# Kernel tuning notes

Hardware: AMD Instinct MI355X
Metric: run time of the kernel (lower is better)

Reference implementation:

```python
"""Hybrid decoder trunk: 2 layers of a macaron block with parallel head-group token mixing.

Each layer (pre-RMSNorm everywhere, plain residual adds):
  x = x + 1/2 * SwiGLU_1(RMSNorm(x))
  h = RMSNorm(x); z = h @ W_in  (one combined projection, columns split among 4 mixers)
     A: short gated conv       y_A = B * conv3(C * x~)            (4 channel groups, 256 ch)
     B: chunked spatial gating y_B = u * (tril(W_s) LN(v) + b)    (4 heads x 64, chunks of 128)
     C: Conformer conv module  y_C = swish(LN(dwconv31(GLU(z_C)))) (4 channel groups, 256 ch)
     D: multi-scale pooling    y_D = scale * groupwise_linear(avgpool_k(w) - w), k in {2,4,8,16}
  x = x + concat(y_A, y_B, y_C, y_D) @ W_out
  x = x + CrossAttn_4heads(RMSNorm(x), RMSNorm(mem))
  x = x + 1/2 * SwiGLU_2(RMSNorm(x))
Final RMSNorm.
Inputs: x (BATCH, SEQ, D_MODEL), mem (BATCH, N_MEM, D_MODEL), per-layer weights stacked on a leading DEPTH axis.
Output: (BATCH, SEQ, D_MODEL).
"""
import math
import jax, jax.numpy as jnp
from jax import lax

D_MODEL = 1024
BATCH = 4
SEQ = 4096
DEPTH = 2

N_MIXERS = 4
MIXER_WIDTH = D_MODEL // N_MIXERS
D_MIX = N_MIXERS * MIXER_WIDTH
GROUPS_PER_MIXER = 4
GROUP_DIM = MIXER_WIDTH // GROUPS_PER_MIXER
D_IN_PROJ = 8 * MIXER_WIDTH
SCONV_K = 3
SGU_CHUNK = 128
CCONV_K = 31
POOL_WINDOWS = (2, 4, 8, 16)
N_XATTN_HEADS = 4
XATTN_HEAD_DIM = D_MODEL // N_XATTN_HEADS
N_MEM = 256
D_FF = 2816
EPS = 1e-6


def rmsnorm(x, g):
    xf = x.astype(jnp.float32)
    y = xf * lax.rsqrt(jnp.mean(xf * xf, axis=-1, keepdims=True) + EPS)
    return (y * g.astype(jnp.float32)).astype(x.dtype)


def layernorm(x, g, b=None):
    xf = x.astype(jnp.float32)
    mu = jnp.mean(xf, axis=-1, keepdims=True)
    var = jnp.mean(jnp.square(xf - mu), axis=-1, keepdims=True)
    y = (xf - mu) * lax.rsqrt(var + EPS) * g.astype(jnp.float32)
    if b is not None:
        y = y + b.astype(jnp.float32)
    return y.astype(x.dtype)


def swiglu_ffn(h, w_in, w_out):
    g, u = jnp.split(h @ w_in, 2, axis=-1)
    return (jax.nn.silu(g) * u) @ w_out


def causal_depthwise_conv(x, w):
    k = w.shape[0]
    return lax.conv_general_dilated(
        x, w[:, None, :].astype(x.dtype), window_strides=(1,), padding=((k - 1, 0),),
        dimension_numbers=("NWC", "WIO", "NWC"), feature_group_count=x.shape[-1])


def mixer_short_conv(bg, cg, xt, conv_w):
    return bg * causal_depthwise_conv(cg * xt, conv_w)


def mixer_spatial_gating(u, v, norm_g, w_s, b_s):
    bsz, s, _ = v.shape
    vn = layernorm(v, norm_g)
    vr = vn.reshape(bsz, s // SGU_CHUNK, SGU_CHUNK, GROUPS_PER_MIXER, GROUP_DIM)
    w_causal = jnp.tril(w_s)
    mixed = jnp.einsum("hts,bcshd->bcthd", w_causal.astype(vr.dtype), vr)
    mixed = mixed + b_s.T[None, None, :, :, None].astype(vr.dtype)
    return u * mixed.reshape(bsz, s, MIXER_WIDTH)


def mixer_conformer_conv(a, g, conv_w, ln_g, ln_b):
    y = a * jax.nn.sigmoid(g)
    y = causal_depthwise_conv(y, conv_w)
    y = layernorm(y, ln_g, ln_b)
    return jax.nn.silu(y)


def mixer_multiscale_pool(w, pool_w, pool_scale):
    bsz, s, _ = w.shape
    wf = w.astype(jnp.float32)
    cs = jnp.cumsum(wf, axis=1)
    pos = jnp.arange(s, dtype=jnp.int32)
    outs = []
    for gi, k in enumerate(POOL_WINDOWS):
        sl = slice(gi * GROUP_DIM, (gi + 1) * GROUP_DIM)
        csg = cs[:, :, sl]
        shifted = jnp.pad(csg, ((0, 0), (k, 0), (0, 0)))[:, :s]
        count = jnp.minimum(pos + 1, k).astype(jnp.float32)[None, :, None]
        outs.append((csg - shifted) / count - wf[:, :, sl])
    pooled = jnp.stack(outs, axis=2).astype(w.dtype)
    y = jnp.einsum("bsgc,gcd->bsgd", pooled, pool_w)
    return y.reshape(bsz, s, MIXER_WIDTH) * pool_scale


def cross_attention(h, m, wq, wkv, wo):
    bsz, s, _ = h.shape
    q = (h @ wq).reshape(bsz, s, N_XATTN_HEADS, XATTN_HEAD_DIM)
    k, v = jnp.split(m @ wkv, 2, axis=-1)
    k = k.reshape(bsz, N_MEM, N_XATTN_HEADS, XATTN_HEAD_DIM)
    v = v.reshape(bsz, N_MEM, N_XATTN_HEADS, XATTN_HEAD_DIM)
    scores = jnp.einsum("bshd,bmhd->bhsm", q, k).astype(jnp.float32) / math.sqrt(XATTN_HEAD_DIM)
    p = jax.nn.softmax(scores, axis=-1).astype(v.dtype)
    o = jnp.einsum("bhsm,bmhd->bshd", p, v).reshape(bsz, s, D_MODEL)
    return o @ wo


def setup_inputs(seed: int = 0) -> dict:
    key = jax.random.key(seed)
    ks = iter(jax.random.split(key, 32))
    L, D, W = DEPTH, D_MODEL, MIXER_WIDTH

    def nrm(shape, fan_in):
        return jax.random.normal(next(ks), shape, jnp.float32) * (fan_in ** -0.5)

    def gain(shape):
        return 1.0 + 0.02 * jax.random.normal(next(ks), shape, jnp.float32)

    def small(shape):
        return 0.02 * jax.random.normal(next(ks), shape, jnp.float32)

    return {
        "x": jax.random.normal(next(ks), (BATCH, SEQ, D), jnp.float32),
        "mem": jax.random.normal(next(ks), (BATCH, N_MEM, D), jnp.float32),
        "norm_ffn1": gain((L, D)),
        "ffn1_w_in": nrm((L, D, 2 * D_FF), D),
        "ffn1_w_out": nrm((L, D_FF, D), D_FF),
        "norm_mix": gain((L, D)),
        "mix_w_in": nrm((L, D, D_IN_PROJ), D),
        "sconv_w": nrm((L, SCONV_K, W), SCONV_K),
        "sgu_norm_g": gain((L, W)),
        "sgu_w": nrm((L, GROUPS_PER_MIXER, SGU_CHUNK, SGU_CHUNK), SGU_CHUNK),
        "sgu_b": gain((L, GROUPS_PER_MIXER, SGU_CHUNK)),
        "cconv_w": nrm((L, CCONV_K, W), CCONV_K),
        "cconv_ln_g": gain((L, W)),
        "cconv_ln_b": small((L, W)),
        "pool_w": nrm((L, len(POOL_WINDOWS), GROUP_DIM, GROUP_DIM), GROUP_DIM),
        "pool_scale": gain((L, W)),
        "mix_w_out": nrm((L, D_MIX, D), D_MIX),
        "norm_xattn": gain((L, D)),
        "norm_mem": gain((L, D)),
        "xattn_wq": nrm((L, D, D), D),
        "xattn_wkv": nrm((L, D, 2 * D), D),
        "xattn_wo": nrm((L, D, D), D),
        "norm_ffn2": gain((L, D)),
        "ffn2_w_in": nrm((L, D, 2 * D_FF), D),
        "ffn2_w_out": nrm((L, D_FF, D), D_FF),
        "norm_final": gain((D,)),
    }


def reference(x, mem, norm_ffn1, ffn1_w_in, ffn1_w_out, norm_mix, mix_w_in, sconv_w,
              sgu_norm_g, sgu_w, sgu_b, cconv_w, cconv_ln_g, cconv_ln_b, pool_w, pool_scale,
              mix_w_out, norm_xattn, norm_mem, xattn_wq, xattn_wkv, xattn_wo,
              norm_ffn2, ffn2_w_in, ffn2_w_out, norm_final):
    W = MIXER_WIDTH
    split_points = [W, 2 * W, 3 * W, 4 * W, 5 * W, 6 * W, 7 * W]
    for l in range(DEPTH):
        x = x + 0.5 * swiglu_ffn(rmsnorm(x, norm_ffn1[l]), ffn1_w_in[l], ffn1_w_out[l])

        h = rmsnorm(x, norm_mix[l])
        z = h @ mix_w_in[l]
        a_b, a_c, a_x, b_u, b_v, c_a, c_g, d_w = jnp.split(z, split_points, axis=-1)
        y_a = mixer_short_conv(a_b, a_c, a_x, sconv_w[l])
        y_b = mixer_spatial_gating(b_u, b_v, sgu_norm_g[l], sgu_w[l], sgu_b[l])
        y_c = mixer_conformer_conv(c_a, c_g, cconv_w[l], cconv_ln_g[l], cconv_ln_b[l])
        y_d = mixer_multiscale_pool(d_w, pool_w[l], pool_scale[l])
        y = jnp.concatenate([y_a, y_b, y_c, y_d], axis=-1)
        x = x + y @ mix_w_out[l]

        x = x + cross_attention(rmsnorm(x, norm_xattn[l]), rmsnorm(mem, norm_mem[l]),
                                xattn_wq[l], xattn_wkv[l], xattn_wo[l])

        x = x + 0.5 * swiglu_ffn(rmsnorm(x, norm_ffn2[l]), ffn2_w_in[l], ffn2_w_out[l])
    return rmsnorm(x, norm_final)
```

## Files before the change

### kernel.hip

```cpp
#include <hip/hip_runtime.h>
#include <hip/hip_cooperative_groups.h>
#include <cstdio>
#include <cstdint>
namespace cg = cooperative_groups;
namespace pg8 {
#define PG8_LAS __attribute__((address_space(3)))
typedef unsigned short bf16_t;
typedef short bf16x8 __attribute__((ext_vector_type(8)));
typedef float f32x4 __attribute__((ext_vector_type(4)));
typedef float f32x2 __attribute__((ext_vector_type(2)));
typedef unsigned u32x4 __attribute__((ext_vector_type(4)));
typedef unsigned u32x2 __attribute__((ext_vector_type(2)));
constexpr int LDR = 3072;
constexpr int BM = 256, BK = 64, HALF = 128, HTB = HALF * BK * 2, STAGE_BYTES = 8 * HTB, NXCD = 8, WGM = 8;

__host__ __device__ __forceinline__ int lds_byte(int r, int c) { const int st = (r >> 4) * 2 + (c >> 5), rr = r & 15, cc = c & 31, ob = rr * 64 + cc * 2; return st * 1024 + (ob ^ (((ob >> 9) & 1) << 5)); }
__host__ __device__ __forceinline__ void stage_rc(int b, int& R, int& C) { const int st = b / 1024, sb = b % 1024, swz = sb ^ (((sb >> 9) & 1) << 5); R = (st >> 1) * 16 + swz / 64; C = (st & 1) * 32 + (swz % 64) / 2; }
__host__ __device__ __forceinline__ int perm32(int rho) { const int n = rho >> 4, i = rho & 15; return 8 * (i >> 2) + 4 * n + (i & 3); }

struct Unit { int pm, pn; };
struct Gemm { const bf16_t* A; const bf16_t* Bt; int lda, ldb, K; long a_pm, a_pn, b_pn, b_pb, b_pm; };
__device__ __forceinline__ Gemm plain_gemm(const bf16_t* A, const bf16_t* Bt, int K) { Gemm g; g.A = A; g.Bt = Bt; g.lda = K; g.ldb = K; g.K = K; g.a_pm = 256L * K; g.a_pn = 0; g.b_pn = 256L * K; g.b_pb = 0; g.b_pm = 0; return g; }

struct StaticOrder {
// ... 230 lines not shown
        if constexpr (!Epi::AFTER_DRAIN) { E(acc, cur, wr, wc, fr, fq, lds + STAGE_BYTES, tid); }
        if (!has_next) break;
#pragma unroll
        for (int a = 0; a < 2; ++a)
#pragma unroll
            for (int b = 0; b < 2; ++b)
#pragma unroll
                for (int m = 0; m < 4; ++m)
#pragma unroll
                    for (int n = 0; n < 2; ++n) acc[a][b][m][n] = (f32x4){0.f, 0.f, 0.f, 0.f};
        cur = nxt; cA = nA; cB = nB; ++ui;
        if constexpr (ALIGN_EPI) { if (wr == 1) PG8_BAR; }
    }
    PG8_WAIT_V(0);
    if constexpr (!ALIGN_EPI) { if (wr == 0) PG8_BAR; }
    PG8_BAR;
    if constexpr (Epi::AFTER_DRAIN) { E.fused(acc, cur, wr, wc, fr, fq, lds, wid, lane); }
#undef PG8_SA
#undef PG8_SB
#undef PG8_STAGE
#undef PG8_LDA
#undef PG8_LDB
#undef PG8_MMA
#undef PG8_WAIT_V
#undef PG8_WAIT_L
#undef PG8_BAR
#undef PG8_SCHED
#undef PG8_APTR
#undef PG8_BPTR
}
}

#ifndef PROBE_MASK
#define PROBE_MASK 0
#endif
#ifndef PROBE_K2
#define PROBE_K2 0
#endif
#ifndef PROBE_EPI
#define PROBE_EPI 0
#endif
namespace mk {
using pg8::bf16_t; using pg8::bf16x8; using pg8::f32x4; using pg8::f32x2; using pg8::u32x4; using pg8::u32x2; using pg8::cvt_pk_bf16;
#define LAS __attribute__((address_space(3)))
constexpr int NWAVES = 8, NTHR = 512;
constexpr int D = 1024, BATCH = 4, SEQ = 4096, M = BATCH * SEQ, DFF = 2816, DZ = 2048, NMEM = 256;
constexpr int LDS_BYTES = 147456, RING_BYTES = 131072;
constexpr size_t MiB = 1u << 20;
constexpr size_t WS_CTL = 0, WS_SS = 1 * MiB, WS_MEMN = 2 * MiB, WS_KB = 6 * MiB, WS_VT = 10 * MiB, WS_W = 14 * MiB, WS_XB = 108 * MiB, WS_R = 140 * MiB, WS_VWO = 236 * MiB, WS_KQ = 244 * MiB, WS_END = 252 * MiB;
constexpr size_t W_LAYER = 47 * MiB;
constexpr size_t W_1IN = 0, W_1OUT = 11 * MiB, W_MIXIN = 16 * MiB + MiB / 2, W_MIXOUT = 20 * MiB + MiB / 2, W_Q = 22 * MiB + MiB / 2, W_KV = 24 * MiB + MiB / 2, W_O = 28 * MiB + MiB / 2,
                 W_2IN = 30 * MiB + MiB / 2, W_2OUT = 41 * MiB + MiB / 2;
constexpr int LDR = pg8::LDR, ZS = LDR, YS = LDR;
constexpr int CW_G2 = 12288;
constexpr int NPH = 24;
constexpr float QSCALE = 1.4426950408889634f / 16.0f;

struct Args { const float* in[26]; float* out; unsigned char* ws; int ph_lo, ph_hi; };

__device__ __forceinline__ float wave_sum(float v) {
#pragma unroll
    for (int o = 1; o < 64; o <<= 1) v += __shfl_xor(v, o);
    return v;
}
__device__ __forceinline__ float bf_lo(unsigned u) { return __uint_as_float(u << 16); }
__device__ __forceinline__ float bf_hi(unsigned u) { return __uint_as_float(u & 0xffff0000u); }
#define LDS_WAIT() asm volatile("s_waitcnt lgkmcnt(0)" ::: "memory")


#define XB_TMO      128
#define XB_XCNT(j)  (256  + 64 * (j))
#define XB_XSUB(j)  (1280 + 64 * (j))
#define XB_XGEN(j)  (2304 + 64 * (j))
#define XB_TOP      3328
#define XB_TOPGEN   3392
#define XCD_BAR_WORDS 3456
#define XB_SPIN_CAP (1u << 20)
__device__ __forceinline__ unsigned xb_ld(unsigned* p)              { return __hip_atomic_load(p, __ATOMIC_RELAXED, __HIP_MEMORY_SCOPE_AGENT); }
__device__ __forceinline__ unsigned xb_add(unsigned* p, unsigned v) { return __hip_atomic_fetch_add(p, v, __ATOMIC_RELAXED, __HIP_MEMORY_SCOPE_AGENT); }
__device__ __forceinline__ unsigned xb_xcc_id() { return (unsigned)__builtin_amdgcn_s_getreg((3 << 11) | 20) & 0xFu; }
#define XB_SPIN(cond, bar) do { unsigned _sp = 0; while (cond) { __builtin_amdgcn_s_sleep(1); \
    if ((++_sp & 255u) == 0u) { if (xb_ld(&(bar)[XB_TMO])) break; if (_sp > XB_SPIN_CAP) { atomicAdd(&(bar)[XB_TMO], 1u); break; } } } } while (0)
struct XcdBarrier { unsigned* bar; unsigned x; volatile LAS unsigned* st; };
__device__ __forceinline__ XcdBarrier xcd_barrier_post(unsigned* bar, volatile LAS unsigned* st) {
    XcdBarrier b; b.bar = bar; b.x = xb_xcc_id(); b.st = st;
    if (threadIdx.x == 0) st[3] = xb_add(&bar[XB_XCNT(b.x)], 1u);
    return b;
}
__device__ __forceinline__ void xcd_barrier_complete(unsigned* bar, unsigned x, unsigned& nloc, unsigned& nx, unsigned& uni) {
    const unsigned G = gridDim.x * gridDim.y * gridDim.z;
    unsigned sum, cnt, mine, sp = 0u, u32 = 0u;
    for (;;) {
        sum = 0u; cnt = 0u; mine = 0u; u32 = 1u;
#pragma unroll
        for (unsigned j = 0; j < 16; ++j) { const unsigned c = xb_ld(&bar[XB_XCNT(j)]); sum += c; cnt += (c > 0u) ? 1u : 0u; mine = (j == x) ? c : mine; u32 &= (c == (j < 8u ? 32u : 0u)) ? 1u : 0u; }
        if (sum == G) break;
        __builtin_amdgcn_s_sleep(1);
        if ((++sp & 255u) == 0u) { if (xb_ld(&bar[XB_TMO])) break; if (sp > XB_SPIN_CAP) { atomicAdd(&bar[XB_TMO], 1u); break; } }
    }
    nloc = mine > 0u ? mine : 1u; nx = cnt > 0u ? cnt : 1u; uni = (sum == G && G == 256u) ? u32 : 0u;
}
__device__ __forceinline__ void xcd_barrier(const XcdBarrier& b, bool flush = true, bool local = false) {
    asm volatile("s_waitcnt vmcnt(0)" ::: "memory");
    __syncthreads();
    if (threadIdx.x == 0) {
        unsigned* bar = b.bar;
        __builtin_amdgcn_s_waitcnt(0);
// ... 26 lines not shown
    asm volatile("s_waitcnt vmcnt(0)" ::: "memory");
    __syncthreads();
    if (threadIdx.x == 0) {
        __builtin_amdgcn_s_waitcnt(0);
        const unsigned old = xb_add(gc, 1u), target = (old / 4u + 1u) * 4u;
        unsigned sp = 0u;
        while (xb_ld(gc) < target) { __builtin_amdgcn_s_sleep(1); if (++sp > (XB_SPIN_CAP << 4)) break; }
        __builtin_amdgcn_fence(__ATOMIC_ACQUIRE, "agent");
        asm volatile("s_waitcnt vmcnt(0)" ::: "memory");
    }
    __syncthreads();
}

struct EpiFinal {
    static constexpr bool PERM = true, AFTER_DRAIN = true, RESID_PREFETCH = false;
    const bf16_t* xb; float* ss; const float* gfin; float* out; float alpha; XcdBarrier bar; bool flush; unsigned* gc;
    __device__ __forceinline__ void fused(f32x4 (&acc)[2][2][4][2], const pg8::Unit& u, int wr, int wc, int fr, int fq, LAS unsigned char* lds, int wid, int lane) const {
        LAS float* Pq = (LAS float*)lds;
        const int tid = wid * 64 + lane;
        const int row0 = u.pm * 256 + wr * 64 + fr, col0 = u.pn * 256 + wc * 32 + 8 * fq;
#pragma unroll
        for (int ai = 0; ai < 2; ++ai)
#pragma unroll
            for (int m = 0; m < 4; ++m) { const int row = row0 + ai * 128 + m * 16; const bf16_t* rowp = xb + (size_t)row * 1024 + col0; float q = 0.f;
#pragma unroll
                for (int bj = 0; bj < 2; ++bj) { const u32x4 b = *(const u32x4*)(rowp + bj * 128);
                    const f32x4 o0 = (f32x4){bf_lo(b.x), bf_hi(b.x), bf_lo(b.y), bf_hi(b.y)} + acc[ai][bj][m][0] * alpha;
                    const f32x4 o1 = (f32x4){bf_lo(b.z), bf_hi(b.z), bf_lo(b.w), bf_hi(b.w)} + acc[ai][bj][m][1] * alpha;
                    acc[ai][bj][m][0] = o0; acc[ai][bj][m][1] = o1;
                    q += ((o0[0] * o0[0] + o0[1] * o0[1]) + (o0[2] * o0[2] + o0[3] * o0[3])) + ((o1[0] * o1[0] + o1[1] * o1[1]) + (o1[2] * o1[2] + o1[3] * o1[3])); }
                q += __shfl_xor(q, 16); q += __shfl_xor(q, 32);
                if (fq == 0) Pq[(ai * 128 + wr * 64 + m * 16 + fr) * 4 + wc] = q; }
        __syncthreads();
        if (tid < 256) { const f32x4 v = *(const LAS f32x4*)(Pq + tid * 4); ss[(size_t)(u.pm * 256 + tid) * 4 + u.pn] = (v[0] + v[1]) + (v[2] + v[3]); }
        if (gc) group_barrier(gc); else xcd_barrier(bar, flush, !flush);
#pragma unroll
        for (int ai = 0; ai < 2; ++ai) {
            if (ai) __syncthreads();
#pragma unroll
            for (int m = 0; m < 4; ++m) { const int rl = wr * 64 + m * 16 + fr; const float rs = pg8::row_rs(ss, u.pm * 256 + ai * 128 + rl);
#pragma unroll
                for (int bj = 0; bj < 2; ++bj)
#pragma unroll
                    for (int n = 0; n < 2; ++n) { const int chunk = bj * 32 + wc * 8 + 2 * fq + n; const f32x4 g = *(const f32x4*)(gfin + u.pn * 256 + 4 * chunk);
                        *(LAS f32x4*)(lds + rl * 1024 + ((chunk ^ fr) * 16)) = acc[ai][bj][m][n] * rs * g; } }
            __syncthreads();
#pragma unroll 4
            for (int j = 0; j < 16; ++j) { const int rl = wid * 16 + j; const f32x4 v = *(const LAS f32x4*)(lds + rl * 1024 + ((lane ^ (rl & 15)) * 16));
                *(f32x4*)(out + (size_t)(u.pm * 256 + ai * 128 + rl) * 1024 + u.pn * 256 + 4 * lane) = v; }
        }
    }
};

__device__ __forceinline__ void p0_transpose_item(const float* W, int K, int N, bf16_t* WT, int dst_row0, const float* gk, LAS float* scr, int k0, int n0, int lane, bool wt = false) {
    f32x4 v[16];
#pragma unroll
    for (int i = 0; i < 16; ++i) { const int kk = 4 * i + (lane >> 4); v[i] = *(const f32x4*)(W + (size_t)(k0 + kk) * N + n0 + 4 * (lane & 15)); }
    if (gk) {
#pragma unroll
        for (int i = 0; i < 16; ++i) { const int kk = 4 * i + (lane >> 4); v[i] = v[i] * gk[k0 + kk]; }
    }
#pragma unroll
    for (int i = 0; i < 16; ++i) { const int kk = 4 * i + (lane >> 4); *(LAS f32x4*)(scr + kk * 68 + ((4 * (lane & 15)) ^ (4 * ((kk >> 3) & 7)))) = v[i]; }
    LDS_WAIT(); asm volatile("" ::: "memory");
    const int c = lane & 7, nl = lane >> 3;
#pragma unroll
    for (int j = 0; j < 8; ++j) { const int n = nl + 8 * j; const LAS float* sp = scr + (8 * c) * 68 + (n ^ (4 * c));
        u32x4 o; o.x = cvt_pk_bf16(sp[0 * 68], sp[1 * 68]); o.y = cvt_pk_bf16(sp[2 * 68], sp[3 * 68]); o.z = cvt_pk_bf16(sp[4 * 68], sp[5 * 68]); o.w = cvt_pk_bf16(sp[6 * 68], sp[7 * 68]);
        bf16_t* dp = WT + (size_t)(dst_row0 + n) * K + k0 + 8 * c;
        if (wt) asm volatile("global_store_dwordx4 %0, %1, off sc1\n\ts_nop 1" :: "v"(dp), "v"(o) : "memory"); else *(u32x4*)dp = o; }
    LDS_WAIT(); asm volatile("" ::: "memory");
}
__device__ __forceinline__ void p0_convert_item(const float* W, int N, bf16_t* Wb, const float* gk, int k0, int n0, int lane) {
    f32x4 v[16];
#pragma unroll
    for (int i = 0; i < 16; ++i) { const int kk = 4 * i + (lane >> 4); v[i] = *(const f32x4*)(W + (size_t)(k0 + kk) * N + n0 + 4 * (lane & 15)); }
#pragma unroll
    for (int i = 0; i < 16; ++i) { const int kk = 4 * i + (lane >> 4); const f32x4 y = v[i] * gk[k0 + kk];
        u32x2 o; o.x = cvt_pk_bf16(y[0], y[1]); o.y = cvt_pk_bf16(y[2], y[3]); *(u32x2*)(Wb + (size_t)(k0 + kk) * N + n0 + 4 * (lane & 15)) = o; }
}
template <bool SWIGLU>
__device__ __forceinline__ bool p0_matrix(int& r, const float* W, int K, int N, bf16_t* WT, const float* gk, LAS float* scr, int lane, bool wt = false) {
    const int nblk = N / 64, items = (K / 64) * nblk;
    if (r >= items) { r -= items; return false; }
    const int kb = r / nblk, nb = r % nblk, n0 = 64 * nb; int dst0 = n0;
    if (SWIGLU) { const int bj = n0 >= DFF ? 1 : 0, j = n0 - bj * DFF; dst0 = 256 * (j >> 7) + 128 * bj + (j & 127); }
    p0_transpose_item(W, K, N, WT, dst0, gk, scr, 64 * kb, n0, lane, wt);
    return true;
}
template <int MAT>
__device__ __forceinline__ bool conv_mat(int& r, const Args& a, int l, LAS float* scr, int lane, bool wt = false) {
    unsigned char* wl = a.ws + WS_W + (size_t)l * W_LAYER;
    if (MAT == 0) return p0_matrix<true>(r, a.in[3] + (size_t)l * D * 2 * DFF, D, 2 * DFF, (bf16_t*)(wl + W_1IN), a.in[2] + l * D, scr, lane, wt);
    if (MAT == 1) return p0_matrix<false>(r, a.in[4] + (size_t)l * DFF * D, DFF, D, (bf16_t*)(wl + W_1OUT), nullptr, scr, lane, wt);
    if (MAT == 2) return p0_matrix<false>(r, a.in[6] + (size_t)l * D * DZ, D, DZ, (bf16_t*)(wl + W_MIXIN), a.in[5] + l * D, scr, lane, wt);
    if (MAT == 3) return p0_matrix<false>(r, a.in[16] + (size_t)l * D * D, D, D, (bf16_t*)(wl + W_MIXOUT), nullptr, scr, lane);
    if (MAT == 4) { if (r >= 256) { r -= 256; return false; } p0_convert_item(a.in[19] + (size_t)l * D * D, D, (bf16_t*)(wl + W_Q), a.in[17] + l * D, 64 * (r / 16), 64 * (r % 16), lane); return true; }
    if (MAT == 5) return p0_matrix<false>(r, a.in[20] + (size_t)l * D * 2 * D, D, 2 * D, (bf16_t*)(wl + W_KV), nullptr, scr, lane);
    if (MAT == 6) return p0_matrix<false>(r, a.in[21] + (size_t)l * D * D, D, D, (bf16_t*)(wl + W_O), nullptr, scr, lane);
    if (MAT == 7) return p0_matrix<true>(r, a.in[23] + (size_t)l * D * 2 * DFF, D, 2 * DFF, (bf16_t*)(wl + W_2IN), a.in[22] + l * D, scr, lane);
    return p0_matrix<false>(r, a.in[24] + (size_t)l * DFF * D, DFF, D, (bf16_t*)(wl + W_2OUT), nullptr, scr, lane, wt);
}
template <int GROUP>
__device__ __forceinline__ void convert_group(const Args& a, LAS unsigned char* lds, int gwx, int ngwx, int wave, int lane_in) {
    int lane = lane_in; asm volatile("" : "+v"(lane));
    LAS float* scr = (LAS float*)(lds + wave * 17408);
    constexpr int TOTAL = GROUP == 0 ? 1408 + 512 + 704 + 512 : GROUP == 1 ? 256 + 256 + 256 + 1408 + 512 : GROUP == 2 ? 704 + 1408 + 704 + 512 + 256 + 256 + 256 : 1408 + 704;
    for (int it = gwx; it < TOTAL; it += ngwx) {
        int r = it;
        if (GROUP == 0) { if (conv_mat<0>(r, a, 0, scr, lane)) continue; if (conv_mat<5>(r, a, 0, scr, lane)) continue; if (conv_mat<1>(r, a, 0, scr, lane)) continue; conv_mat<2>(r, a, 0, scr, lane); }
        if (GROUP == 1) { if (conv_mat<3>(r, a, 0, scr, lane)) continue; if (conv_mat<4>(r, a, 0, scr, lane)) continue;
                          if (conv_mat<6>(r, a, 0, scr, lane)) continue; if (conv_mat<7>(r, a, 0, scr, lane)) continue; conv_mat<5>(r, a, 1, scr, lane); }
        if (GROUP == 2) { if (conv_mat<8>(r, a, 0, scr, lane, true)) continue; if (conv_mat<0>(r, a, 1, scr, lane, true)) continue; if (conv_mat<1>(r, a, 1, scr, lane, true)) continue; if (conv_mat<2>(r, a, 1, scr, lane, true)) continue;
                          if (conv_mat<3>(r, a, 1, scr, lane)) continue; if (conv_mat<4>(r, a, 1, scr, lane)) continue; conv_mat<6>(r, a, 1, scr, lane); }
        if (GROUP == 3) { if (conv_mat<7>(r, a, 1, scr, lane)) continue; conv_mat<8>(r, a, 1, scr, lane); }
    }
}
__device__ __forceinline__ void p0_prologue(const Args& a, LAS unsigned char* lds, int gw, int NGW, int wave, int lane) {
    unsigned char* ws = a.ws;
    convert_group<0>(a, lds, gw, NGW, wave, lane);
    bf16_t* XB = (bf16_t*)(ws + WS_XB); float* SS = (float*)(ws + WS_SS);
    for (int m = gw; m < M; m += NGW) {
        const f32x4* xr = (const f32x4*)(a.in[0] + (size_t)m * D) + lane; float s = 0.f;
        unsigned long long* o8 = (unsigned long long*)(XB + (size_t)m * D) + lane;
#pragma unroll
        for (int j = 0; j < 4; ++j) { const f32x4 v = xr[64 * j]; s += (v[0] * v[0] + v[1] * v[1]) + (v[2] * v[2] + v[3] * v[3]);
            o8[64 * j] = (unsigned long long)cvt_pk_bf16(v[0], v[1]) | ((unsigned long long)cvt_pk_bf16(v[2], v[3]) << 32); }
        s = wave_sum(s);
        if (lane < 4) SS[(size_t)m * 4 + lane] = lane == 0 ? s : 0.f;
    }
    for (int m = gw; m < 2 * BATCH * NMEM; m += NGW) {
        const int l = m / (BATCH * NMEM), rr = m % (BATCH * NMEM);
        const f32x4* xr = (const f32x4*)(a.in[1] + (size_t)rr * D) + lane; const f32x4* gr = (const f32x4*)(a.in[18] + l * D) + lane; f32x4 v[4]; float s = 0.f;
#pragma unroll
        for (int j = 0; j < 4; ++j) { v[j] = xr[64 * j]; s += (v[j][0] * v[j][0] + v[j][1] * v[j][1]) + (v[j][2] * v[j][2] + v[j][3] * v[j][3]); }
        const float rs = 1.0f / sqrtf(wave_sum(s) * (1.0f / D) + 1e-6f);
        unsigned long long* o8 = (unsigned long long*)((bf16_t*)(ws + WS_MEMN) + (size_t)m * D) + lane;
#pragma unroll
        for (int j = 0; j < 4; ++j) { const f32x4 g = gr[64 * j]; const f32x4 y = v[j] * rs * g;
            o8[64 * j] = (unsigned long long)cvt_pk_bf16(y[0], y[1]) | ((unsigned long long)cvt_pk_bf16(y[2], y[3]) << 32); }
    }
}

__device__ __forceinline__ f32x4 bf4_lo(const u32x4 u) { return (f32x4){bf_lo(u.x), bf_hi(u.x), bf_lo(u.y), bf_hi(u.y)}; }
__device__ __forceinline__ f32x4 bf4_hi(const u32x4 u) { return (f32x4){bf_lo(u.z), bf_hi(u.z), bf_lo(u.w), bf_hi(u.w)}; }
__device__ __forceinline__ void mixer_a(const bf16_t* Z, bf16_t* Y, const float* sw, int ch, int tid) {
    const int m0 = ch * 128, t0 = m0 & (SEQ - 1);
    const int cg8 = tid & 31, c = 8 * cg8;
    const f32x4 w0l = *(const f32x4*)(sw + c), w0h = *(const f32x4*)(sw + c + 4), w1l = *(const f32x4*)(sw + 256 + c), w1h = *(const f32x4*)(sw + 256 + c + 4), w2l = *(const f32x4*)(sw + 512 + c), w2h = *(const f32x4*)(sw + 512 + c + 4);
#pragma unroll 4
    for (int it = 0; it < 8; ++it) {
        const int tl = (tid >> 5) + 16 * it, tpos = t0 + tl; const bf16_t* zr = Z + (size_t)(m0 + tl) * ZS + c;
        const u32x4 zero = (u32x4){0u, 0u, 0u, 0u};
        const u32x4 ub = *(const u32x4*)zr, uc0 = *(const u32x4*)(zr + 256), ux0 = *(const u32x4*)(zr + 512);
        u32x4 uc1 = *(const u32x4*)(zr - ZS + 256), ux1 = *(const u32x4*)(zr - ZS + 512);
        u32x4 uc2 = *(const u32x4*)(zr - 2 * ZS + 256), ux2 = *(const u32x4*)(zr - 2 * ZS + 512);
        if (tpos < 1) uc1 = zero; if (tpos < 2) uc2 = zero;
        const f32x4 yl = bf4_lo(ub) * (w0l * (bf4_lo(uc2) * bf4_lo(ux2)) + w1l * (bf4_lo(uc1) * bf4_lo(ux1)) + w2l * (bf4_lo(uc0) * bf4_lo(ux0)));
        const f32x4 yh = bf4_hi(ub) * (w0h * (bf4_hi(uc2) * bf4_hi(ux2)) + w1h * (bf4_hi(uc1) * bf4_hi(ux1)) + w2h * (bf4_hi(uc0) * bf4_hi(ux0)));
        u32x4 o; o.x = cvt_pk_bf16(yl[0], yl[1]); o.y = cvt_pk_bf16(yl[2], yl[3]); o.z = cvt_pk_bf16(yh[0], yh[1]); o.w = cvt_pk_bf16(yh[2], yh[3]);
        *(u32x4*)(Y + (size_t)(m0 + tl) * YS + c) = o;
    }
}
__device__ __forceinline__ void mixer_d(const bf16_t* Z, bf16_t* Y, const float* pw, const float* pscale, LAS unsigned char* lds, int hd, int tid) {
    constexpr int PS = 264;
    LAS bf16_t* WT = (LAS bf16_t*)lds;
// ... 184 lines not shown
    pg8::StaticOrder S; S.init(1024, 1024, G, c2);
    pg8::EpiBf16 E{(bf16_t*)(ws + WS_VWO) + (size_t)b * 1024 * 1024, 1024, nullptr, 1.0f, -1};
    pg8::gemm_phase<pg8::EpiBf16, pg8::StaticOrder, true>(lds, g, S, E);
}

__device__ __forceinline__ void kq_gemm(LAS unsigned char* lds, unsigned char* ws, int ll, int b, int G, int c2) {
    pg8::Gemm g; g.A = (const bf16_t*)(ws + WS_KB) + (size_t)ll * 1024 * 2048 + (size_t)b * 256 * 2048; g.Bt = (const bf16_t*)(ws + WS_W + (size_t)ll * W_LAYER + W_Q);
    g.lda = 2048; g.ldb = 1024; g.K = 256; g.a_pm = 256; g.a_pn = 0; g.b_pn = 256L * 1024; g.b_pb = 0; g.b_pm = 256;
    pg8::StaticOrder S; S.init(1024, 1024, G, c2);
    pg8::EpiBf16 E{(bf16_t*)(ws + WS_KQ) + (size_t)b * 1024 * 1024, 1024, nullptr, 1.0f, -1};
    pg8::gemm_phase<pg8::EpiBf16, pg8::StaticOrder, true>(lds, g, S, E);
}

__global__ void __launch_bounds__(NTHR, 2) mk_fwd(Args args) {
    extern __shared__ __attribute__((aligned(16))) unsigned char lds_raw[];
    LAS unsigned char* lds = (LAS unsigned char*)lds_raw;
    const int tid = threadIdx.x, lane = tid & 63, wave = __builtin_amdgcn_readfirstlane(tid >> 6);
    const int G = gridDim.x, bx0 = blockIdx.x;
    const int gw = bx0 * NWAVES + wave, NGW = G * NWAVES;
    unsigned char* ws = args.ws;
    float* X = args.out;
    bf16_t* XB = (bf16_t*)(ws + WS_XB); float* SS = (float*)(ws + WS_SS);
    bf16_t* ACT = (bf16_t*)(ws + WS_R); bf16_t* Zb = ACT; bf16_t* Yb = ACT + 2048;
    bf16_t* Pb = ACT;
    const int lo = args.ph_lo, hi = args.ph_hi;
    cg::grid_group grid = cg::this_grid();
    volatile LAS unsigned* bst = (volatile LAS unsigned*)(lds + RING_BYTES + 8192);
    if (tid < 4) bst[tid] = 0u;
    __syncthreads();
    XcdBarrier xbar; xbar.bar = (unsigned*)(ws + WS_CTL); xbar.x = 0; xbar.st = bst;
    if (hi - lo > 1) xbar = xcd_barrier_post((unsigned*)(ws + WS_CTL), bst);
    const bool fuse_final = (lo == 0 && hi == NPH && G == 256);
    if (lo < 0) grid.sync();
#define IN(k) (lo <= (k) && (k) < hi)
#define SEAMF(k, f) do { if (IN(k) && IN((k) + 1)) { xcd_barrier(xbar, (f) || !loc); if (PROBE_MASK & (1 << 10)) xcd_barrier(xbar); } } while (0)
#define SEAM(k) SEAMF(k, true)
#define SEAML(k) do { if (IN(k) && IN((k) + 1)) { if (gcnt) group_barrier(gcnt); else xcd_barrier(xbar, true, false); if (PROBE_MASK & (1 << 10)) xcd_barrier(xbar); } } while (0)
#define WG_SEAM() do { asm volatile("s_waitcnt vmcnt(0)" ::: "memory"); __syncthreads(); } while (0)
#define REP(cls) for (int rep_ = 0; rep_ < ((PROBE_MASK >> (cls)) & 1) + 1; ++rep_)

    bool loc = false;
    if (IN(0)) REP(0) p0_prologue(args, lds, gw, NGW, wave, lane);
    SEAM(0);
    int bx = bx0;
    if (IN(0) && IN(1) && bst[2] != 0u) { bx = (int)(bst[3] * 8u + xbar.x); loc = true; }
    bx = __builtin_amdgcn_readfirstlane(bx);
    unsigned* gcnt = loc ? (unsigned*)(ws + WS_CTL) + 8192 + 64 * (bx & 63) : nullptr;
    if ((PROBE_MASK & (1 << 12)) && IN(0) && IN(1) && !loc) { for (int i_ = 0; i_ < 20; ++i_) xcd_barrier(xbar); }
#pragma unroll 1
    for (int l = 0; l < 2; ++l) {
        const int pb = 1 + 11 * l;
        unsigned char* wl = ws + WS_W + (size_t)l * W_LAYER;
        if (IN(pb + 0)) {
            if (l == 0) {
                kv_gemm(lds, ws, 0, G, (bx + 2 * G - 128) % G);
                if (bx >= 160) convert_group<1>(args, lds, (bx - 160) * NWAVES + wave, (G - 160) * NWAVES, wave, lane);
            } else { if (bx >= 128) convert_group<3>(args, lds, (bx - 128) * NWAVES + wave, (G - 128) * NWAVES, wave, lane); }
            __syncthreads();
            REP(1) { pg8::Gemm g = pg8::plain_gemm(XB, (const bf16_t*)(wl + W_1IN), D); pg8::StaticOrder S; S.init(M, 2 * DFF, G, bx);
              pg8::EpiSwiGLU E{ACT, SS, build_rs_table(SS, S, lds, tid)}; pg8::gemm_phase<pg8::EpiSwiGLU, pg8::StaticOrder, true>(lds, g, S, E); }
        }
        SEAML(pb + 0);
        if (IN(pb + 1)) REP(2) { pg8::Gemm g = pg8::plain_gemm(ACT, (const bf16_t*)(wl + W_1OUT), DFF); g.lda = LDR; g.a_pm = 256L * LDR; pg8::StaticOrder S; S.init(M, D, G, bx);
            pg8::EpiResid E{XB, SS, rep_ == 0 ? 0.5f : 0.f}; pg8::gemm_phase<pg8::EpiResid, pg8::StaticOrder, false>(lds, g, S, E); }
        SEAML(pb + 1);
        if (IN(pb + 2)) REP(3) { pg8::Gemm g = pg8::plain_gemm(XB, (const bf16_t*)(wl + W_MIXIN), D); pg8::StaticOrder S; S.init(M, DZ, G, bx);
            pg8::EpiBf16 E{Zb, ZS, SS, 1.0f, build_rs_table(SS, S, lds, tid)}; pg8::gemm_phase<pg8::EpiBf16, pg8::StaticOrder, true>(lds, g, S, E); }
        SEAM(pb + 2);
        if (IN(pb + 3)) REP(4) {
            for (int u = bx; u < 768; u += G) {
                int ptid = tid; asm volatile("" : "+v"(ptid));
                if (u < 256) mixer_c(Zb, Yb, args.in[11] + l * 31 * 256, args.in[12] + l * 256, args.in[13] + l * 256, lds, u, ptid);
                else if (u < 512) mixer_d(Zb, Yb, args.in[14] + (size_t)l * 4 * 64 * 64, args.in[15] + l * 256, lds, u - 256, ptid);
                else if (u < 640) mixer_b(Zb, Yb, args.in[8] + l * 256, args.in[9] + (size_t)l * 4 * 128 * 128, args.in[10] + l * 4 * 128, lds, u - 512, ptid);
                else mixer_a(Zb, Yb, args.in[7] + l * 3 * 256, u - 640, ptid);
            }
            for (int b = 0; b < 4; ++b) vwo_gemm(lds, ws, l, b, G, (bx + 2 * G - 192 - 16 * b) % G);
            for (int b = 0; b < 4; ++b) kq_gemm(lds, ws, l, b, G, (bx + 2 * G - 128 - 16 * b) % G);
        }
        SEAM(pb + 3);
        if (IN(pb + 4)) REP(5) { pg8::Gemm g = pg8::plain_gemm(Yb, (const bf16_t*)(wl + W_MIXOUT), D); g.lda = LDR; g.a_pm = 256L * LDR; if (PROBE_K2 && rep_ == 1) g.K = PROBE_K2;
            pg8::StaticOrder S; S.init(M, D, G, bx);
            pg8::EpiResid E{XB, SS, rep_ == 0 ? 1.0f : 0.f}; pg8::gemm_phase<pg8::EpiResid, pg8::StaticOrder, false>(lds, g, S, E); }
        SEAML(pb + 4);
        if (IN(pb + 5)) REP(6) { pg8::Gemm g = pg8::plain_gemm(XB, (const bf16_t*)(ws + WS_KQ), D); g.b_pb = 1024L * 1024; pg8::StaticOrder S; S.init(M, D, G, bx);
            pg8::EpiSoftmax E{Pb, SS, QSCALE, build_rs_table(SS, S, lds, tid)}; pg8::gemm_phase<pg8::EpiSoftmax, pg8::StaticOrder, false>(lds, g, S, E); }
        SEAML(pb + 7);
        if (IN(pb + 8)) REP(9) { pg8::Gemm g = pg8::plain_gemm(Pb, (const bf16_t*)(ws + WS_VWO), D); g.b_pb = 1024L * 1024; g.lda = LDR; g.a_pm = 256L * LDR; pg8::StaticOrder S; S.init(M, D, G, bx);
            pg8::EpiResid E{XB, SS, rep_ == 0 ? 1.0f : 0.f}; pg8::gemm_phase<pg8::EpiResid, pg8::StaticOrder, false>(lds, g, S, E); }
        SEAML(pb + 8);
        if (IN(pb + 9)) {
            if (l == 0) {
                kv_gemm(lds, ws, 1, G, (bx + 2 * G - 128) % G);
                if (bx >= 160) { convert_group<2>(args, lds, (bx - 160) * NWAVES + wave, (G - 160) * NWAVES, wave, lane);
                    asm volatile("s_waitcnt vmcnt(0)" ::: "memory"); __syncthreads();
                    if (tid == 0) xb_add((unsigned*)(ws + WS_CTL) + CW_G2, 1u); }
            }
            __syncthreads();
            REP(1) { pg8::Gemm g = pg8::plain_gemm(XB, (const bf16_t*)(wl + W_2IN), D); pg8::StaticOrder S; S.init(M, 2 * DFF, G, bx);
            pg8::EpiSwiGLU E{ACT, SS, build_rs_table(SS, S, lds, tid)}; pg8::gemm_phase<pg8::EpiSwiGLU, pg8::StaticOrder, true>(lds, g, S, E); } }
        SEAML(pb + 9);
        if (IN(pb + 10)) {
            if (l == 0 && IN(pb + 9)) {
                if (tid == 0) { unsigned sp = 0u; while (xb_ld((unsigned*)(ws + WS_CTL) + CW_G2) < (unsigned)(G - 160)) { __builtin_amdgcn_s_sleep(2); if (++sp > (XB_SPIN_CAP << 4)) break; }
                    __builtin_amdgcn_fence(__ATOMIC_ACQUIRE, "agent"); asm volatile("s_waitcnt vmcnt(0)" ::: "memory"); }
                __syncthreads();
            }
            if (l == 1 && fuse_final) {
                pg8::Gemm g = pg8::plain_gemm(ACT, (const bf16_t*)(wl + W_2OUT), DFF); g.lda = LDR; g.a_pm = 256L * LDR; pg8::StaticOrder S; S.init(M, D, G, bx);
                EpiFinal E{XB, SS, args.in[25], X, 0.5f, xbar, !loc, gcnt}; pg8::gemm_phase<EpiFinal, pg8::StaticOrder, false>(lds, g, S, E);
            } else REP(2) { pg8::Gemm g = pg8::plain_gemm(ACT, (const bf16_t*)(wl + W_2OUT), DFF); g.lda = LDR; g.a_pm = 256L * LDR; pg8::StaticOrder S; S.init(M, D, G, bx);
                pg8::EpiResid E{XB, SS, rep_ == 0 ? 0.5f : 0.f}; pg8::gemm_phase<pg8::EpiResid, pg8::StaticOrder, false>(lds, g, S, E); } }
        if (l == 0) SEAML(pb + 10); else if (!fuse_final) SEAMF(pb + 10, true);
    }
    if (IN(23) && !fuse_final) REP(11) {
        const f32x4* gf = (const f32x4*)args.in[25] + lane;
        for (int m = gw; m < M; m += NGW) { const float rs = pg8::row_rs(SS, m); const u32x2* xr = (const u32x2*)(XB + (size_t)m * D) + lane; f32x4* orow = (f32x4*)(X + (size_t)m * D) + lane;
#pragma unroll
            for (int j = 0; j < 4; ++j) { const u32x2 u = xr[64 * j]; const f32x4 v = (f32x4){bf_lo(u.x), bf_hi(u.x), bf_lo(u.y), bf_hi(u.y)};
                orow[64 * j] = v * rs * gf[64 * j]; } }
    }
#undef IN
#undef SEAM
#undef SEAML
#undef REP
#undef WG_SEAM
}
}
#define MK_MODE 0

#ifndef MK_MODE
#define MK_MODE 0
#endif
extern "C" void kernel_launch(void* const* d_in, const int* in_sizes, int n_in, void* d_out, int out_size, void* d_ws, size_t ws_size, hipStream_t stream) {
    using namespace mk;
    static int grid = 0;
    if (grid == 0) {
        if (n_in != 26 || out_size != M * D || ws_size < WS_END) { fprintf(stderr, "kernel_launch: unexpected shapes (n_in %d out %d ws %zu)\n", n_in, out_size, ws_size); grid = -1; return; }
        int dev = 0, cus = 0, per_cu = 0;
        hipGetDevice(&dev); hipDeviceGetAttribute(&cus, hipDeviceAttributeMultiprocessorCount, dev);
        if (hipFuncSetAttribute((const void*)mk_fwd, hipFuncAttributeMaxDynamicSharedMemorySize, LDS_BYTES) != hipSuccess) { fprintf(stderr, "kernel_launch: hipFuncSetAttribute failed\n"); grid = -1; return; }
        if (hipOccupancyMaxActiveBlocksPerMultiprocessor(&per_cu, (const void*)mk_fwd, NTHR, LDS_BYTES) != hipSuccess || per_cu < 1) { fprintf(stderr, "kernel_launch: occupancy query failed (%d)\n", per_cu); per_cu = 1; }
        (void)hipGetLastError();
        grid = cus * per_cu;
        if (grid != 256) { fprintf(stderr, "kernel_launch: built for a 256-workgroup grid (256 CUs x 1 workgroup), got %d; nothing launched\n", grid); grid = -1; return; }
        fprintf(stderr, "kernel_launch: cus %d per_cu %d grid %d\n", cus, per_cu, grid);
    }
    if (grid < 0) return;
    Args a{};
    for (int i = 0; i < 26; ++i) a.in[i] = (const float*)d_in[i];
    a.out = (float*)d_out; a.ws = (unsigned char*)d_ws;
#if MK_MODE == 0
    a.ph_lo = 0; a.ph_hi = NPH;
    if (hipMemsetAsync((char*)d_ws + WS_CTL, 0, 65536, stream) != hipSuccess) { fprintf(stderr, "kernel_launch: memset of the barrier words failed\n"); return; }
    void* kargs[] = {&a};
    hipError_t e = hipLaunchCooperativeKernel((const void*)mk_fwd, dim3(grid), dim3(NTHR), kargs, LDS_BYTES, stream);
    if (e != hipSuccess) fprintf(stderr, "kernel_launch: cooperative launch failed: %s (grid %d)\n", hipGetErrorString(e), grid);
#else
    for (int p = 0; p < NPH; ++p) { a.ph_lo = p; a.ph_hi = p + 1; hipLaunchKernelGGL(mk_fwd, dim3(grid), dim3(NTHR), LDS_BYTES, stream, a); }
#endif
// ... 2 lines not shown
```

Measured before the change: 1.420 ms.

## Run SwiGLU GEMMs before side work and replace counter wait with full seam

In the FFN-in phases, the SwiGLU GEMM now runs first, and the KV GEMM and weight-conversion side work follow it instead of preceding it. The custom atomic counter handshake for convert group 2 (write-through stores, a counter increment and a spin-wait before the FFN-out phase) is removed. A full grid seam with a memory flush now sits after phase pb+9 in layer 0. The aim is to get the critical-path GEMM started earlier and simplify synchronisation. The cost is a heavier grid barrier and less overlap of the conversion work with the following GEMM.

```diff
diff --git a/kernel.hip b/kernel.hip
--- a/kernel.hip
+++ b/kernel.hip
@@ -306,7 +306,6 @@
 constexpr size_t W_1IN = 0, W_1OUT = 11 * MiB, W_MIXIN = 16 * MiB + MiB / 2, W_MIXOUT = 20 * MiB + MiB / 2, W_Q = 22 * MiB + MiB / 2, W_KV = 24 * MiB + MiB / 2, W_O = 28 * MiB + MiB / 2,
                  W_2IN = 30 * MiB + MiB / 2, W_2OUT = 41 * MiB + MiB / 2;
 constexpr int LDR = pg8::LDR, ZS = LDR, YS = LDR;
-constexpr int CW_G2 = 12288;
 constexpr int NPH = 24;
 constexpr float QSCALE = 1.4426950408889634f / 16.0f;
 
@@ -439,7 +438,7 @@
     }
 };
 
-__device__ __forceinline__ void p0_transpose_item(const float* W, int K, int N, bf16_t* WT, int dst_row0, const float* gk, LAS float* scr, int k0, int n0, int lane, bool wt = false) {
+__device__ __forceinline__ void p0_transpose_item(const float* W, int K, int N, bf16_t* WT, int dst_row0, const float* gk, LAS float* scr, int k0, int n0, int lane) {
     f32x4 v[16];
 #pragma unroll
     for (int i = 0; i < 16; ++i) { const int kk = 4 * i + (lane >> 4); v[i] = *(const f32x4*)(W + (size_t)(k0 + kk) * N + n0 + 4 * (lane & 15)); }
@@ -454,8 +453,7 @@
 #pragma unroll
     for (int j = 0; j < 8; ++j) { const int n = nl + 8 * j; const LAS float* sp = scr + (8 * c) * 68 + (n ^ (4 * c));
         u32x4 o; o.x = cvt_pk_bf16(sp[0 * 68], sp[1 * 68]); o.y = cvt_pk_bf16(sp[2 * 68], sp[3 * 68]); o.z = cvt_pk_bf16(sp[4 * 68], sp[5 * 68]); o.w = cvt_pk_bf16(sp[6 * 68], sp[7 * 68]);
-        bf16_t* dp = WT + (size_t)(dst_row0 + n) * K + k0 + 8 * c;
-        if (wt) asm volatile("global_store_dwordx4 %0, %1, off sc1\n\ts_nop 1" :: "v"(dp), "v"(o) : "memory"); else *(u32x4*)dp = o; }
+        *(u32x4*)(WT + (size_t)(dst_row0 + n) * K + k0 + 8 * c) = o; }
     LDS_WAIT(); asm volatile("" ::: "memory");
 }
 __device__ __forceinline__ void p0_convert_item(const float* W, int N, bf16_t* Wb, const float* gk, int k0, int n0, int lane) {
@@ -467,26 +465,26 @@
         u32x2 o; o.x = cvt_pk_bf16(y[0], y[1]); o.y = cvt_pk_bf16(y[2], y[3]); *(u32x2*)(Wb + (size_t)(k0 + kk) * N + n0 + 4 * (lane & 15)) = o; }
 }
 template <bool SWIGLU>
-__device__ __forceinline__ bool p0_matrix(int& r, const float* W, int K, int N, bf16_t* WT, const float* gk, LAS float* scr, int lane, bool wt = false) {
+__device__ __forceinline__ bool p0_matrix(int& r, const float* W, int K, int N, bf16_t* WT, const float* gk, LAS float* scr, int lane) {
     const int nblk = N / 64, items = (K / 64) * nblk;
     if (r >= items) { r -= items; return false; }
     const int kb = r / nblk, nb = r % nblk, n0 = 64 * nb; int dst0 = n0;
     if (SWIGLU) { const int bj = n0 >= DFF ? 1 : 0, j = n0 - bj * DFF; dst0 = 256 * (j >> 7) + 128 * bj + (j & 127); }
-    p0_transpose_item(W, K, N, WT, dst0, gk, scr, 64 * kb, n0, lane, wt);
+    p0_transpose_item(W, K, N, WT, dst0, gk, scr, 64 * kb, n0, lane);
     return true;
 }
 template <int MAT>
-__device__ __forceinline__ bool conv_mat(int& r, const Args& a, int l, LAS float* scr, int lane, bool wt = false) {
+__device__ __forceinline__ bool conv_mat(int& r, const Args& a, int l, LAS float* scr, int lane) {
     unsigned char* wl = a.ws + WS_W + (size_t)l * W_LAYER;
-    if (MAT == 0) return p0_matrix<true>(r, a.in[3] + (size_t)l * D * 2 * DFF, D, 2 * DFF, (bf16_t*)(wl + W_1IN), a.in[2] + l * D, scr, lane, wt);
-    if (MAT == 1) return p0_matrix<false>(r, a.in[4] + (size_t)l * DFF * D, DFF, D, (bf16_t*)(wl + W_1OUT), nullptr, scr, lane, wt);
-    if (MAT == 2) return p0_matrix<false>(r, a.in[6] + (size_t)l * D * DZ, D, DZ, (bf16_t*)(wl + W_MIXIN), a.in[5] + l * D, scr, lane, wt);
+    if (MAT == 0) return p0_matrix<true>(r, a.in[3] + (size_t)l * D * 2 * DFF, D, 2 * DFF, (bf16_t*)(wl + W_1IN), a.in[2] + l * D, scr, lane);
+    if (MAT == 1) return p0_matrix<false>(r, a.in[4] + (size_t)l * DFF * D, DFF, D, (bf16_t*)(wl + W_1OUT), nullptr, scr, lane);
+    if (MAT == 2) return p0_matrix<false>(r, a.in[6] + (size_t)l * D * DZ, D, DZ, (bf16_t*)(wl + W_MIXIN), a.in[5] + l * D, scr, lane);
     if (MAT == 3) return p0_matrix<false>(r, a.in[16] + (size_t)l * D * D, D, D, (bf16_t*)(wl + W_MIXOUT), nullptr, scr, lane);
     if (MAT == 4) { if (r >= 256) { r -= 256; return false; } p0_convert_item(a.in[19] + (size_t)l * D * D, D, (bf16_t*)(wl + W_Q), a.in[17] + l * D, 64 * (r / 16), 64 * (r % 16), lane); return true; }
     if (MAT == 5) return p0_matrix<false>(r, a.in[20] + (size_t)l * D * 2 * D, D, 2 * D, (bf16_t*)(wl + W_KV), nullptr, scr, lane);
     if (MAT == 6) return p0_matrix<false>(r, a.in[21] + (size_t)l * D * D, D, D, (bf16_t*)(wl + W_O), nullptr, scr, lane);
     if (MAT == 7) return p0_matrix<true>(r, a.in[23] + (size_t)l * D * 2 * DFF, D, 2 * DFF, (bf16_t*)(wl + W_2IN), a.in[22] + l * D, scr, lane);
-    return p0_matrix<false>(r, a.in[24] + (size_t)l * DFF * D, DFF, D, (bf16_t*)(wl + W_2OUT), nullptr, scr, lane, wt);
+    return p0_matrix<false>(r, a.in[24] + (size_t)l * DFF * D, DFF, D, (bf16_t*)(wl + W_2OUT), nullptr, scr, lane);
 }
 template <int GROUP>
 __device__ __forceinline__ void convert_group(const Args& a, LAS unsigned char* lds, int gwx, int ngwx, int wave, int lane_in) {
@@ -498,7 +496,7 @@
         if (GROUP == 0) { if (conv_mat<0>(r, a, 0, scr, lane)) continue; if (conv_mat<5>(r, a, 0, scr, lane)) continue; if (conv_mat<1>(r, a, 0, scr, lane)) continue; conv_mat<2>(r, a, 0, scr, lane); }
         if (GROUP == 1) { if (conv_mat<3>(r, a, 0, scr, lane)) continue; if (conv_mat<4>(r, a, 0, scr, lane)) continue;
                           if (conv_mat<6>(r, a, 0, scr, lane)) continue; if (conv_mat<7>(r, a, 0, scr, lane)) continue; conv_mat<5>(r, a, 1, scr, lane); }
-        if (GROUP == 2) { if (conv_mat<8>(r, a, 0, scr, lane, true)) continue; if (conv_mat<0>(r, a, 1, scr, lane, true)) continue; if (conv_mat<1>(r, a, 1, scr, lane, true)) continue; if (conv_mat<2>(r, a, 1, scr, lane, true)) continue;
+        if (GROUP == 2) { if (conv_mat<8>(r, a, 0, scr, lane)) continue; if (conv_mat<0>(r, a, 1, scr, lane)) continue; if (conv_mat<1>(r, a, 1, scr, lane)) continue; if (conv_mat<2>(r, a, 1, scr, lane)) continue;
                           if (conv_mat<3>(r, a, 1, scr, lane)) continue; if (conv_mat<4>(r, a, 1, scr, lane)) continue; conv_mat<6>(r, a, 1, scr, lane); }
         if (GROUP == 3) { if (conv_mat<7>(r, a, 1, scr, lane)) continue; conv_mat<8>(r, a, 1, scr, lane); }
     }
@@ -789,13 +787,13 @@
         const int pb = 1 + 11 * l;
         unsigned char* wl = ws + WS_W + (size_t)l * W_LAYER;
         if (IN(pb + 0)) {
+            REP(1) { pg8::Gemm g = pg8::plain_gemm(XB, (const bf16_t*)(wl + W_1IN), D); pg8::StaticOrder S; S.init(M, 2 * DFF, G, bx);
+              pg8::EpiSwiGLU E{ACT, SS, build_rs_table(SS, S, lds, tid)}; pg8::gemm_phase<pg8::EpiSwiGLU, pg8::StaticOrder, true>(lds, g, S, E); }
+            __syncthreads();
             if (l == 0) {
                 kv_gemm(lds, ws, 0, G, (bx + 2 * G - 128) % G);
                 if (bx >= 160) convert_group<1>(args, lds, (bx - 160) * NWAVES + wave, (G - 160) * NWAVES, wave, lane);
             } else { if (bx >= 128) convert_group<3>(args, lds, (bx - 128) * NWAVES + wave, (G - 128) * NWAVES, wave, lane); }
-            __syncthreads();
-            REP(1) { pg8::Gemm g = pg8::plain_gemm(XB, (const bf16_t*)(wl + W_1IN), D); pg8::StaticOrder S; S.init(M, 2 * DFF, G, bx);
-              pg8::EpiSwiGLU E{ACT, SS, build_rs_table(SS, S, lds, tid)}; pg8::gemm_phase<pg8::EpiSwiGLU, pg8::StaticOrder, true>(lds, g, S, E); }
         }
         SEAML(pb + 0);
         if (IN(pb + 1)) REP(2) { pg8::Gemm g = pg8::plain_gemm(ACT, (const bf16_t*)(wl + W_1OUT), DFF); g.lda = LDR; g.a_pm = 256L * LDR; pg8::StaticOrder S; S.init(M, D, G, bx);
@@ -827,22 +825,15 @@
             pg8::EpiResid E{XB, SS, rep_ == 0 ? 1.0f : 0.f}; pg8::gemm_phase<pg8::EpiResid, pg8::StaticOrder, false>(lds, g, S, E); }
         SEAML(pb + 8);
         if (IN(pb + 9)) {
+            REP(1) { pg8::Gemm g = pg8::plain_gemm(XB, (const bf16_t*)(wl + W_2IN), D); pg8::StaticOrder S; S.init(M, 2 * DFF, G, bx);
+            pg8::EpiSwiGLU E{ACT, SS, build_rs_table(SS, S, lds, tid)}; pg8::gemm_phase<pg8::EpiSwiGLU, pg8::StaticOrder, true>(lds, g, S, E); }
+            __syncthreads();
             if (l == 0) {
                 kv_gemm(lds, ws, 1, G, (bx + 2 * G - 128) % G);
-                if (bx >= 160) { convert_group<2>(args, lds, (bx - 160) * NWAVES + wave, (G - 160) * NWAVES, wave, lane);
-                    asm volatile("s_waitcnt vmcnt(0)" ::: "memory"); __syncthreads();
-                    if (tid == 0) xb_add((unsigned*)(ws + WS_CTL) + CW_G2, 1u); }
-            }
-            __syncthreads();
-            REP(1) { pg8::Gemm g = pg8::plain_gemm(XB, (const bf16_t*)(wl + W_2IN), D); pg8::StaticOrder S; S.init(M, 2 * DFF, G, bx);
-            pg8::EpiSwiGLU E{ACT, SS, build_rs_table(SS, S, lds, tid)}; pg8::gemm_phase<pg8::EpiSwiGLU, pg8::StaticOrder, true>(lds, g, S, E); } }
-        SEAML(pb + 9);
+                if (bx >= 160) convert_group<2>(args, lds, (bx - 160) * NWAVES + wave, (G - 160) * NWAVES, wave, lane);
+            } }
+        if (l == 0) SEAMF(pb + 9, true); else SEAML(pb + 9);
         if (IN(pb + 10)) {
-            if (l == 0 && IN(pb + 9)) {
-                if (tid == 0) { unsigned sp = 0u; while (xb_ld((unsigned*)(ws + WS_CTL) + CW_G2) < (unsigned)(G - 160)) { __builtin_amdgcn_s_sleep(2); if (++sp > (XB_SPIN_CAP << 4)) break; }
-                    __builtin_amdgcn_fence(__ATOMIC_ACQUIRE, "agent"); asm volatile("s_waitcnt vmcnt(0)" ::: "memory"); }
-                __syncthreads();
-            }
             if (l == 1 && fuse_final) {
                 pg8::Gemm g = pg8::plain_gemm(ACT, (const bf16_t*)(wl + W_2OUT), DFF); g.lda = LDR; g.a_pm = 256L * LDR; pg8::StaticOrder S; S.init(M, D, G, bx);
                 EpiFinal E{XB, SS, args.in[25], X, 0.5f, xbar, !loc, gcnt}; pg8::gemm_phase<EpiFinal, pg8::StaticOrder, false>(lds, g, S, E);
```

After: 1.413 ms (median of 2 runs). Within noise of the previous version (-0.5%).
